# Kernel optimization log

Hardware: AMD Instinct MI355X
Metric: run time of the kernel (lower is better)

The kernel has to match this reference:

```python
import math
import jax
import jax.numpy as jnp
from jax import lax

D_MODEL = 1024
BATCH = 16
SEQ = 256
DEPTH = 4
DEC_BATCH = 4
DEC_SEQ = 4096
PAST_LEN = 512

GRID_W = 64
EPS = 1e-6
A_WIDTH = 512
A_CONV = 3
SSM_INNER = 1024
SSM_HEAD_DIM = 64
SSM_HEADS = SSM_INNER // SSM_HEAD_DIM
SSM_GROUPS = 2
SSM_STATE = 128
SSM_CONV = 3
SSM_CONV_DIM = SSM_INNER + 2 * SSM_GROUPS * SSM_STATE
CHUNK = 128
MLA_HEADS = 8
Q_LORA = 256
KV_LORA = 256
NOPE_DIM = 64
ROPE_DIM = 32
V_DIM = 64
QK_DIM = NOPE_DIM + ROPE_DIM
ROPE_BASE = 10000.0
Q_BLOCK = 128
FF_DIM = -(-8 * D_MODEL // (3 * 256)) * 256
N_BRANCH = 3
IN_SIZES = (A_WIDTH, A_WIDTH, A_WIDTH,
            SSM_INNER, SSM_CONV_DIM, SSM_HEADS,
            Q_LORA, KV_LORA, ROPE_DIM,
            N_BRANCH * D_MODEL)
IN_COLS = sum(IN_SIZES)


def rms_norm(x, w):
    xf = x.astype(jnp.float32)
    y = xf * lax.rsqrt(jnp.mean(xf * xf, axis=-1, keepdims=True) + EPS)
    return (y * w.astype(jnp.float32)).astype(x.dtype)


def split_columns(proj):
    outs, start = [], 0
    for size in IN_SIZES:
        outs.append(proj[..., start:start + size])
        start += size
    return outs


def conv3_centred(x, w):
    xp = jnp.pad(x, ((0, 0), (1, 1), (0, 0)))
    return xp[:, :-2] * w[0] + xp[:, 1:-1] * w[1] + xp[:, 2:] * w[2]


def axial_rope_tables(n_tokens):
    n_rows = n_tokens // GRID_W
    row = jnp.repeat(jnp.arange(n_rows, dtype=jnp.float32), GRID_W)
    col = jnp.tile(jnp.arange(GRID_W, dtype=jnp.float32), n_rows)
    pairs_per_axis = ROPE_DIM // 4
    inv = ROPE_BASE ** (-jnp.arange(pairs_per_axis, dtype=jnp.float32) / pairs_per_axis)
    ang = jnp.concatenate([row[:, None] * inv, col[:, None] * inv], axis=-1)
    return jnp.cos(ang), jnp.sin(ang)


def apply_rope(x, cos, sin):
    half = ROPE_DIM // 2
    x1, x2 = x[..., :half], x[..., half:]
    cos, sin = cos.astype(x.dtype), sin.astype(x.dtype)
    return jnp.concatenate([x1 * cos - x2 * sin, x1 * sin + x2 * cos], axis=-1)


def short_conv_branch(a_x, a_b, a_c, conv_w, w_out):
    return (a_b * conv3_centred(a_c * a_x, conv_w)) @ w_out


def ssd_chunked(x, dt, a, bmat, cmat, h0):
    bsz, seq = x.shape[:2]
    nc = seq // CHUNK
    hg = SSM_HEADS // SSM_GROUPS
    xg = x.reshape(bsz, nc, CHUNK, SSM_GROUPS, hg, SSM_HEAD_DIM)
    dtg = dt.reshape(bsz, nc, CHUNK, SSM_GROUPS, hg)
    bg = bmat.reshape(bsz, nc, CHUNK, SSM_GROUPS, SSM_STATE)
    cg = cmat.reshape(bsz, nc, CHUNK, SSM_GROUPS, SSM_STATE)
    cum = jnp.cumsum(dtg * a.reshape(SSM_GROUPS, hg), axis=2)
    seg = cum[:, :, :, None] - cum[:, :, None, :]
    lower = jnp.tril(jnp.ones((CHUNK, CHUNK), dtype=bool))[:, :, None, None]
    decay = jnp.exp(jnp.where(lower, seg, -jnp.inf))
    cb = jnp.einsum('bcign,bcjgn->bcijg', cg, bg)
    w_intra = decay * cb[..., None] * dtg[:, :, None]
    y_diag = jnp.einsum('bcijgh,bcjghp->bcighp', w_intra, xg)
    to_end = jnp.exp(cum[:, :, -1:] - cum) * dtg
    chunk_states = jnp.einsum('bcjgh,bcjgn,bcjghp->bcghpn', to_end, bg, xg)
    chunk_decay = jnp.exp(cum[:, :, -1])

    def step(h, inp):
        st, dec = inp
        return h * dec[..., None, None] + st, h

    h_init = h0.reshape(bsz, SSM_GROUPS, hg, SSM_HEAD_DIM, SSM_STATE)
    h_final, h_enter = lax.scan(step, h_init,
                                (jnp.moveaxis(chunk_states, 1, 0), jnp.moveaxis(chunk_decay, 1, 0)))
    h_enter = jnp.moveaxis(h_enter, 0, 1)
    y_off = jnp.einsum('bcign,bcghpn->bcighp', cg, h_enter) * jnp.exp(cum)[..., None]
    y = (y_diag + y_off).reshape(bsz, seq, SSM_HEADS, SSM_HEAD_DIM)
    return y, h_final.reshape(bsz, SSM_HEADS, SSM_HEAD_DIM, SSM_STATE)


def ssm_branch(s_z, s_xbc, s_dt, conv_w, conv_b, a_log, dt_bias, d_skip, norm_w, w_out, h0_fwd, h0_bwd):
    bsz, seq = s_z.shape[:2]
    xbc = jax.nn.silu(conv3_centred(s_xbc, conv_w) + conv_b)
    gn = SSM_GROUPS * SSM_STATE
    x = xbc[..., :SSM_INNER].reshape(bsz, seq, SSM_HEADS, SSM_HEAD_DIM).astype(jnp.float32)
    bm = xbc[..., SSM_INNER:SSM_INNER + gn].reshape(bsz, seq, SSM_GROUPS, SSM_STATE).astype(jnp.float32)
    cm = xbc[..., SSM_INNER + gn:].reshape(bsz, seq, SSM_GROUPS, SSM_STATE).astype(jnp.float32)
    dt_raw = s_dt.astype(jnp.float32)
    ys, finals = [], []
    for d, h0 in enumerate((h0_fwd, h0_bwd)):
        dt = jax.nn.softplus(dt_raw + dt_bias[d].astype(jnp.float32))
        a = -jnp.exp(a_log[d].astype(jnp.float32))
        if d == 0:
            y_d, h_d = ssd_chunked(x, dt, a, bm, cm, h0.astype(jnp.float32))
        else:
            y_d, h_d = ssd_chunked(jnp.flip(x, 1), jnp.flip(dt, 1), a, jnp.flip(bm, 1),
                                   jnp.flip(cm, 1), h0.astype(jnp.float32))
            y_d = jnp.flip(y_d, 1)
        ys.append(y_d + d_skip[d].astype(jnp.float32)[:, None] * x)
        finals.append(h_d.astype(s_z.dtype))
    y = (ys[0] + ys[1]).reshape(bsz, seq, SSM_INNER)
    y = rms_norm(y * jax.nn.silu(s_z.astype(jnp.float32)), norm_w).astype(s_z.dtype)
    return y @ w_out, finals[0], finals[1]


def block_attention(q_nope, q_rope, k_nope, k_rope, v):
    bsz, lq = q_nope.shape[:2]
    nb = lq // Q_BLOCK
    scale = 1.0 / math.sqrt(QK_DIM)

    def to_blocks(t):
        return jnp.moveaxis(t.reshape(bsz, nb, Q_BLOCK, *t.shape[2:]), 1, 0)

    def one_block(qb):
        qn, qr = qb
        s = jnp.einsum('bqhd,bkhd->bhqk', qn, k_nope) + jnp.einsum('bqhd,bkd->bhqk', qr, k_rope)
        p = jax.nn.softmax(s.astype(jnp.float32) * scale, axis=-1).astype(v.dtype)
        return jnp.einsum('bhqk,bkhd->bqhd', p, v)

    o = lax.map(one_block, (to_blocks(q_nope), to_blocks(q_rope)))
    return jnp.moveaxis(o, 0, 1).reshape(bsz, lq, MLA_HEADS * V_DIM)


def mla_branch(m_cq, m_ckv, m_kr, q_norm_w, w_uq, kv_norm_w, w_ukv, w_out, ctx_kv, rope_tabs):
    bsz, seq = m_cq.shape[:2]
    q = (rms_norm(m_cq, q_norm_w) @ w_uq).reshape(bsz, seq, MLA_HEADS, QK_DIM)
    q_nope, q_rope = q[..., :NOPE_DIM], q[..., NOPE_DIM:]
    ckv = rms_norm(m_ckv, kv_norm_w)
    if rope_tabs is None:
        ckv_all, kr_all = ckv, m_kr
    else:
        cos, sin = rope_tabs
        q_rope = apply_rope(q_rope, cos[:, None], sin[:, None])
        ckv_all = jnp.concatenate([ctx_kv[0], ckv], axis=1)
        kr_all = jnp.concatenate([ctx_kv[1], apply_rope(m_kr, cos, sin)], axis=1)
    kv = (ckv_all @ w_ukv).reshape(bsz, ckv_all.shape[1], MLA_HEADS, NOPE_DIM + V_DIM)
    out = block_attention(q_nope, q_rope, kv[..., :NOPE_DIM], kr_all, kv[..., NOPE_DIM:])
    return out @ w_out, ckv, m_kr


def trunk_layer(x, cond, p, ctx_kv, h0_fwd, h0_bwd, rope_tabs):
    mod = jax.nn.silu(cond) @ p['w_ada'] + p['b_ada']
    sh1, sc1, g1, sh2, sc2, g2 = [m[:, None, :] for m in jnp.split(mod, 6, axis=-1)]
    h = rms_norm(x, p['norm1_w']) * (1.0 + sc1) + sh1
    a_x, a_b, a_c, s_z, s_xbc, s_dt, m_cq, m_ckv, m_kr, gate_logits = split_columns(h @ p['w_in'])
    y_a = short_conv_branch(a_x, a_b, a_c, p['a_conv_w'], p['w_a_out'])
    y_b, hf, hb = ssm_branch(s_z, s_xbc, s_dt, p['ssm_conv_w'], p['ssm_conv_b'], p['ssm_a_log'],
                             p['ssm_dt_bias'], p['ssm_d'], p['ssm_norm_w'], p['w_b_out'], h0_fwd, h0_bwd)
    y_c, ckv, kr = mla_branch(m_cq, m_ckv, m_kr, p['q_norm_w'], p['w_uq'], p['kv_norm_w'],
                              p['w_ukv'], p['w_c_out'], ctx_kv, rope_tabs)
    gates = jax.nn.sigmoid(gate_logits.astype(jnp.float32)).astype(x.dtype)
    gates = gates.reshape(x.shape[0], x.shape[1], N_BRANCH, D_MODEL)
    merged = gates[..., 0, :] * y_a + gates[..., 1, :] * y_b + gates[..., 2, :] * y_c
    x = x + g1 * (merged @ p['w_o'])
    h2 = rms_norm(x, p['norm2_w']) * (1.0 + sc2) + sh2
    ff = (jax.nn.silu(h2 @ p['w_ff1']) * (h2 @ p['w_ff3'])) @ p['w_ff2']
    x = x + g2 * ff
    return x, ckv, kr, hf, hb


def setup_inputs(seed: int = 0) -> dict:
    key = jax.random.key(seed)
    ks = jax.random.split(key, 32)
    f32 = jnp.float32

    def nrm(k, shape, scale=1.0):
        return jax.random.normal(k, shape, f32) * scale

    def gain(k, shape):
        return 1.0 + 0.1 * jax.random.normal(k, shape, f32)

    dt0 = jnp.exp(jax.random.uniform(ks[13], (DEPTH, 2, SSM_HEADS), f32, math.log(1e-3), math.log(1e-1)))
    st_shape = (DEC_BATCH, DEPTH, SSM_HEADS, SSM_HEAD_DIM, SSM_STATE)
    return {
        'x_prompt': nrm(ks[0], (BATCH, SEQ, D_MODEL)),
        'x_sample': nrm(ks[1], (DEC_BATCH, DEC_SEQ, D_MODEL)),
        'c': nrm(ks[2], (DEC_BATCH, D_MODEL)),
        'cache_ckv': nrm(ks[3], (DEC_BATCH, DEPTH, PAST_LEN, KV_LORA)),
        'cache_krope': nrm(ks[4], (DEC_BATCH, DEPTH, PAST_LEN, ROPE_DIM)),
        'state_ssm_fwd': nrm(ks[5], st_shape, 0.5),
        'state_ssm_bwd': nrm(ks[6], st_shape, 0.5),
        'c_ctx': nrm(ks[7], (D_MODEL,)),
        'w_in': nrm(ks[8], (DEPTH, D_MODEL, IN_COLS), D_MODEL ** -0.5),
        'a_conv_w': nrm(ks[9], (DEPTH, A_CONV, A_WIDTH), A_CONV ** -0.5),
        'w_a_out': nrm(ks[10], (DEPTH, A_WIDTH, D_MODEL), A_WIDTH ** -0.5),
        'ssm_conv_w': nrm(ks[11], (DEPTH, SSM_CONV, SSM_CONV_DIM), SSM_CONV ** -0.5),
        'ssm_conv_b': nrm(ks[12], (DEPTH, SSM_CONV_DIM), 0.02),
        'ssm_a_log': jnp.log(jax.random.uniform(ks[14], (DEPTH, 2, SSM_HEADS), f32, 1.0, 16.0)),
        'ssm_dt_bias': dt0 + jnp.log(-jnp.expm1(-dt0)),
        'ssm_d': gain(ks[15], (DEPTH, 2, SSM_HEADS)),
        'ssm_norm_w': gain(ks[16], (DEPTH, SSM_INNER)),
        'w_b_out': nrm(ks[17], (DEPTH, SSM_INNER, D_MODEL), SSM_INNER ** -0.5),
        'q_norm_w': gain(ks[18], (DEPTH, Q_LORA)),
        'w_uq': nrm(ks[19], (DEPTH, Q_LORA, MLA_HEADS * QK_DIM), Q_LORA ** -0.5),
        'kv_norm_w': gain(ks[20], (DEPTH, KV_LORA)),
        'w_ukv': nrm(ks[21], (DEPTH, KV_LORA, MLA_HEADS * (NOPE_DIM + V_DIM)), KV_LORA ** -0.5),
        'w_c_out': nrm(ks[22], (DEPTH, MLA_HEADS * V_DIM, D_MODEL), (MLA_HEADS * V_DIM) ** -0.5),
        'w_o': nrm(ks[23], (DEPTH, D_MODEL, D_MODEL), D_MODEL ** -0.5),
        'w_ada': nrm(ks[24], (DEPTH, D_MODEL, 6 * D_MODEL), 0.5 * D_MODEL ** -0.5),
        'b_ada': nrm(ks[25], (DEPTH, 6 * D_MODEL), 0.02),
# ... rest of the reference not shown
```

## Files before the change

kernel.hip:

```cpp
#include <hip/hip_runtime.h>
#include <hip/hip_cooperative_groups.h>
#include <cstdio>
namespace cg = cooperative_groups;

#ifndef PROBE_DUP
#define PROBE_DUP 0
#endif
#ifndef USE_GSYNC
#define USE_GSYNC 0
#endif
#ifndef GEMM_MODE_PROBE
#define GEMM_MODE_PROBE 1
#endif
#ifndef MULTI
#define MULTI 0
#endif

#define DI __device__ __forceinline__
typedef unsigned short u16;
typedef unsigned int u32;
using bf16x8 = __attribute__((ext_vector_type(8))) short;
using f32x16 = __attribute__((ext_vector_type(16))) float;
using u32x4 = __attribute__((ext_vector_type(4))) unsigned;
using u32x2 = __attribute__((ext_vector_type(2))) unsigned;
// ... 193 lines not shown
  const int lr = tid >> 3, lc = (tid & 7) * 8;
  const u16* gb = Act + (size_t)lr * ldact + lc;
  const size_t sb32 = (size_t)32 * ldact;
  const int kq = K >> 4;
  const u16* gw = Wfm + ((size_t)((nrow0 >> 5) + w) * kq + ks0) * 512 + lane * 8;
  const int so = lr * 72 + lc;
  const int nk = (Kp ? Kp : K) >> 6;
  u32x4 rb[4];
  bf16x8 wa[4], wb[4];
#pragma unroll
  for (int p = 0; p < 4; ++p) rb[p] = *(const u32x4*)(gb + p * sb32);
#pragma unroll
  for (int ks = 0; ks < 4; ++ks) wa[ks] = *(const bf16x8*)(gw + ks * 512);
  __syncthreads();
#pragma unroll
  for (int p = 0; p < 4; ++p) *(u32x4*)(sB + so + 32 * 72 * p) = rb[p];
  __syncthreads();
  const int fo_b = (lane & 31) * 72 + (lane >> 5) * 8;
  auto compute = [&](int cur, bf16x8 (&wf)[4]) {
    const u16* pb = sB + cur * 128 * 72 + fo_b;
#pragma unroll
    for (int ks = 0; ks < 4; ++ks) {
#pragma unroll
      for (int j = 0; j < 4; ++j) acc[j] = MFMA(wf[ks], *(const bf16x8*)(pb + j * 32 * 72 + ks * 16), acc[j]);
    }
  };
  for (int kt = 0; kt < nk; kt += 2) {
    {
      const int k0 = (kt + 1) * 64;
#pragma unroll
      for (int p = 0; p < 4; ++p) rb[p] = *(const u32x4*)(gb + p * sb32 + k0);
#pragma unroll
      for (int ks = 0; ks < 4; ++ks) wb[ks] = *(const bf16x8*)(gw + ((kt + 1) * 4 + ks) * 512);
    }
    compute(0, wa);
#pragma unroll
    for (int p = 0; p < 4; ++p) *(u32x4*)(sB + 128 * 72 + so + 32 * 72 * p) = rb[p];
    __syncthreads();
    {
      const int kn = (kt + 2 < nk) ? kt + 2 : nk - 1;
#pragma unroll
      for (int p = 0; p < 4; ++p) rb[p] = *(const u32x4*)(gb + p * sb32 + kn * 64);
#pragma unroll
      for (int ks = 0; ks < 4; ++ks) wa[ks] = *(const bf16x8*)(gw + (kn * 4 + ks) * 512);
    }
    compute(1, wb);
    if (kt + 2 < nk) {
#pragma unroll
      for (int p = 0; p < 4; ++p) *(u32x4*)(sB + so + 32 * 72 * p) = rb[p];
    }
    __syncthreads();
  }
}
template <class F> DI void stage_bf16_w4(F f) {
  u16* sC = (u16*)smem;
  const int lane = TID() & 63, w = TID() >> 6, h = lane >> 5, c = lane & 31;
#pragma unroll
  for (int j = 0; j < 4; ++j)
#pragma unroll
    for (int g = 0; g < 4; ++g) {
      u32x2 pk; pk[0] = pk2(f(j, 4 * g), f(j, 4 * g + 1)); pk[1] = pk2(f(j, 4 * g + 2), f(j, 4 * g + 3));
      *(u32x2*)(sC + (j * 32 + c) * 136 + w * 32 + 8 * g + 4 * h) = pk;
    }
  __syncthreads();
}

template <class F> DI void stage_bf16_w4u(F f) {
  u16* sC = (u16*)smem;
  const int lane = TID() & 63, w = TID() >> 6, h = lane >> 5, c = lane & 31;
#pragma unroll
  for (int j = 0; j < 4; ++j)
#pragma unroll
    for (int g = 0; g < 2; ++g) {
      u32x2 pk; pk[0] = pk2(f(j, 4 * g), f(j, 4 * g + 1)); pk[1] = pk2(f(j, 4 * g + 2), f(j, 4 * g + 3));
      *(u32x2*)(sC + (j * 32 + c) * 72 + w * 16 + 8 * g + 4 * h) = pk;
    }
  __syncthreads();
}
DI void stage_f32_w4(f32x16 (&acc)[4]) {
  float* sC = (float*)smem;
  const int lane = TID() & 63, w = TID() >> 6, h = lane >> 5, c = lane & 31;
#pragma unroll
  for (int j = 0; j < 4; ++j)
#pragma unroll
    for (int g = 0; g < 4; ++g) {
      f4 v; v[0] = acc[j][4 * g]; v[1] = acc[j][4 * g + 1]; v[2] = acc[j][4 * g + 2]; v[3] = acc[j][4 * g + 3];
      *(f4*)(sC + (j * 32 + c) * 132 + w * 32 + 8 * g + 4 * h) = v;
    }
  __syncthreads();
}
DI void zero_acc(f32x16 (&acc)[2][2]) {
#pragma unroll
  for (int i = 0; i < 2; ++i)
#pragma unroll
    for (int j = 0; j < 2; ++j)
#pragma unroll
      for (int r = 0; r < 16; ++r) acc[i][j][r] = 0.f;
}
template <class F> DI void epi(f32x16 (&acc)[2][2], F f) {
  const int lane = TID() & 63, w = TID() >> 6, wm = w >> 1, wn = w & 1, h = lane >> 5, c = lane & 31;
#pragma unroll
  for (int i = 0; i < 2; ++i)
#pragma unroll
    for (int j = 0; j < 2; ++j)
#pragma unroll
      for (int r = 0; r < 16; ++r) f(wm * 64 + i * 32 + crow(r, h), wn * 64 + j * 32 + c, acc[i][j][r]);
// ... 210 lines not shown
    for (int i = BID() * 256 + tid; i < n4; i += nb * 256) X4[i] = (i < nc4) ? xp[i] : xs[i - nc4];
  }
  float* sm = (float*)smem;
  float* MOD = (float*)(WSP(p) + WS_MOD);
  __syncthreads();
  for (int i = tid; i < 5 * 1024; i += 256) {
    const int cb = i >> 10, k = i & 1023;
    const float cv = cb == 0 ? INP(p, I_CCTX)[k] : INP(p, I_C)[(cb - 1) * 1024 + k];
    sm[i] = silu_f(cv);
  }
  __syncthreads();
  float* red = sm + 5 * 1024;
  for (int it = BID(); it < NLAYER * 48; it += nb) {
    const int l = it / 48, n0 = (it % 48) * 128;
    const int c4 = (tid & 31) * 4, kg = tid >> 5;
    float a[5][4];
#pragma unroll
    for (int cb = 0; cb < 5; ++cb)
#pragma unroll
      for (int e = 0; e < 4; ++e) a[cb][e] = 0.f;
    const float* wsrc = INP(p, I_WADA) + (size_t)l * 1024 * 6144 + n0 + c4;
    for (int k = kg * 128; k < kg * 128 + 128; ++k) {
      const f4 wv = *(const f4*)(wsrc + (size_t)k * 6144);
#pragma unroll
      for (int cb = 0; cb < 5; ++cb) {
        const float s = sm[cb * 1024 + k];
#pragma unroll
        for (int e = 0; e < 4; ++e) a[cb][e] += s * wv[e];
      }
    }
    __syncthreads();
#pragma unroll
    for (int cb = 0; cb < 5; ++cb)
#pragma unroll
      for (int e = 0; e < 4; ++e) red[(kg * 5 + cb) * 128 + c4 + e] = a[cb][e];
    __syncthreads();
    for (int o = tid; o < 5 * 128; o += 256) {
      const int cb = o >> 7, n = o & 127;
      float s = INP(p, I_BADA)[l * 6144 + n0 + n];
#pragma unroll
      for (int g = 0; g < 8; ++g) s += red[(g * 5 + cb) * 128 + n];
      MOD[((size_t)l * 5 + cb) * 6144 + n0 + n] = s;
    }
  }
}

DI void l1_phase(const Params& p, int l) {
  u16* W = (u16*)(WSP(p) + WS_W);
  conv_matrix(INP(p, I_WIN) + (size_t)l * 1024 * INC, 1024, INC, NPROJ, W + W_IN, nullptr, 2, 0, 0);
  conv_matrix(INP(p, I_WIN) + (size_t)l * 1024 * INC + NPROJ, 1024, INC, 3072, W + W_GATE, nullptr, 2, 0, 300);
  conv_matrix(INP(p, I_F1) + (size_t)l * 1024 * FF, 1024, FF, FF, W + W_F13, nullptr, 6, 0, 64);
  conv_matrix(INP(p, I_F3) + (size_t)l * 1024 * FF, 1024, FF, FF, W + W_F13, nullptr, 6, 16, 128);
  conv_matrix(INP(p, I_F2) + (size_t)l * FF * 1024, FF, 1024, 1024, W + W_F2, nullptr, 2, 0, 192);
  conv_matrix(INP(p, I_WAO) + (size_t)l * 512 * 1024, 512, 1024, 1024, W + W_A, nullptr, 2, 0, 32);
  conv_matrix(INP(p, I_WBO) + (size_t)l * 1024 * 1024, 1024, 1024, 1024, W + W_B, INP(p, I_SNW) + l * 1024, 2, 0, 96);
  conv_matrix(INP(p, I_WUQ) + (size_t)l * 256 * 768, 256, 768, 768, W + W_UQ, INP(p, I_QNW) + l * 256, 0, 0, 160);
  conv_matrix(INP(p, I_WUKV) + (size_t)l * 256 * 1024, 256, 1024, 1024, W + W_UKV, nullptr, 0, 0, 224);
  conv_matrix(INP(p, I_WCO) + (size_t)l * 512 * 1024, 512, 1024, 1024, W + W_C, nullptr, 2, 0, 16);
  conv_matrix(INP(p, I_WO) + (size_t)l * 1024 * 1024, 1024, 1024, 1024, W + W_O, nullptr, 2, 0, 80);
  norm_phase(p, l, 0);
}

DI void l2_phase(const Params& p, int l, int& nbar) {
  const u16* H = (const u16*)(WSP(p) + WS_H);
  const u16* W = (const u16*)(WSP(p) + WS_W) + W_IN;
  u16* ACT = (u16*)(WSP(p) + WS_ACT);
  float* DT = (float*)(WSP(p) + WS_DT);
  constexpr int NT = 37;
  TILE_LOOP(160 * NT) {
    group_sync(p, nbar);
    if (idx >= 160 * NT) continue;
    int mt, nt; decode_tile(idx, NT, mt, nt);
    f32x16 acc[4];
#pragma unroll
    for (int j = 0; j < 4; ++j)
#pragma unroll
      for (int r = 0; r < 16; ++r) acc[j][r] = 0.f;
    gemm_tile_wf4(W, 1024, nt * 128, H + (size_t)mt * 128 * 1024, 1024, acc);
    const int m0 = mt * 128, n0 = nt * 128;
    if (nt == 32 || (nt == 36 && mt < 32)) {
      const int lane = TID() & 63, w = TID() >> 6, h = lane >> 5, c = lane & 31;
#pragma unroll
      for (int j = 0; j < 4; ++j)
#pragma unroll
        for (int r = 0; r < 16; ++r) {
          const int t = m0 + j * 32 + c, cc = n0 + w * 32 + crow(r, h);
          const float v = acc[j][r];
          if (cc >= C_DT && cc < C_DT + 16) DT[t * 16 + cc - C_DT] = v;
          if (cc >= C_KR && cc < NPROJ && t < TC) OUTP(p)[O_KR + ((size_t)((t >> 8) * 4 + l) * 256 + (t & 255)) * 32 + (cc - C_KR)] = v;
        }
    }
    stage_bf16_w4([&](int j, int r) { return acc[j][r]; });
    copy_out_bf16<128>(ACT + (size_t)m0 * LDA + n0, LDA, NPROJ - n0);
  }
}

DI void unpack8(const u32x4 v, float (&f)[8]) {
#pragma unroll
  for (int i = 0; i < 4; ++i) { f[2 * i] = bflo(v[i]); f[2 * i + 1] = bfhi(v[i]); }
}
DI u32x4 pack8(const float (&f)[8]) { u32x4 o; o[0] = pk2(f[0], f[1]); o[1] = pk2(f[2], f[3]); o[2] = pk2(f[4], f[5]); o[3] = pk2(f[6], f[7]); return o; }

DI void l3_phase(const Params& p, int l) {
  const u16* ACT = (const u16*)(WSP(p) + WS_ACT);
  const int tid = TID(), nb = gridDim.x;
  {
    u16* YA = (u16*)(WSP(p) + WS_YA);
    const float* cw = INP(p, I_ACW) + l * 3 * 512;
    for (int it = BID() * 256 + tid; it < T * 64; it += nb * 256) {
      const int t = it >> 6, c8 = (it & 63) * 8;
      const int pos = t < TC ? (t & 255) : ((t - TC) & 4095);
      const int L = t < TC ? 256 : 4096;
      const u16* row = ACT + (size_t)t * LDA;
      float u0[8], u1[8], u2[8], ab[8], a1[8], a2[8];
      unpack8(*(const u32x4*)(row + C_AX + c8), a1); unpack8(*(const u32x4*)(row + C_AC + c8), a2);
#pragma unroll
      for (int e = 0; e < 8; ++e) u1[e] = a1[e] * a2[e];
      if (pos > 0) {
        unpack8(*(const u32x4*)(row - LDA + C_AX + c8), a1); unpack8(*(const u32x4*)(row - LDA + C_AC + c8), a2);
#pragma unroll
        for (int e = 0; e < 8; ++e) u0[e] = a1[e] * a2[e];
      } else {
#pragma unroll
        for (int e = 0; e < 8; ++e) u0[e] = 0.f;
      }
      if (pos < L - 1) {
        unpack8(*(const u32x4*)(row + LDA + C_AX + c8), a1); unpack8(*(const u32x4*)(row + LDA + C_AC + c8), a2);
#pragma unroll
        for (int e = 0; e < 8; ++e) u2[e] = a1[e] * a2[e];
      } else {
#pragma unroll
        for (int e = 0; e < 8; ++e) u2[e] = 0.f;
      }
      unpack8(*(const u32x4*)(row + C_AB + c8), ab);
      float o[8];
#pragma unroll
      for (int e = 0; e < 8; ++e) o[e] = ab[e] * (cw[c8 + e] * u0[e] + cw[512 + c8 + e] * u1[e] + cw[1024 + c8 + e] * u2[e]);
      *(u32x4*)(YA + (size_t)t * 512 + c8) = pack8(o);
    }
  }
  {
    u16* XT = (u16*)(WSP(p) + WS_XT); u16* BCP = (u16*)(WSP(p) + WS_BCP); u16* BT = (u16*)(WSP(p) + WS_BT);
    const float* cw = INP(p, I_SCW) + l * 3 * 1536;
    const float* cbias = INP(p, I_SCB) + l * 1536;
    u16* sr = (u16*)smem;
    for (int it = BID(); it < 160 * 24; it += nb) {
// ... 463 lines not shown
    __syncthreads();
  }
  const float lt = l_run + __shfl_xor(l_run, 32);
  const float invl = 1.f / lt;
  const int tq = t0 + 32 * w + c;
#pragma unroll
  for (int vt = 0; vt < 2; ++vt)
#pragma unroll
    for (int g = 0; g < 4; ++g) {
      u32x2 pk; pk[0] = pk2(O[vt][4 * g] * invl, O[vt][4 * g + 1] * invl); pk[1] = pk2(O[vt][4 * g + 2] * invl, O[vt][4 * g + 3] * invl);
      *(u32x2*)(YC + (size_t)tq * 512 + hh * 64 + 32 * vt + 8 * g + 4 * h) = pk;
    }
}

DI void l5_phase(const Params& p, int l, int rep = 0) {
  u32* ctr = (u32*)(WSP(p) + WS_CTR) + l + 8 * rep;
  int* sitem = (int*)(smem + 73728 - 16);
  constexpr int NITEMS = 128 + 1024 + 256 + 512;
  while (true) {
    __syncthreads();
    if (TID() == 0) *sitem = (int)atomicAdd(ctr, 1u);
    __syncthreads();
    const int it = *sitem;
    if (it >= NITEMS) break;
    if (it < 128) ssd_unit(p, l, it);
    else if (it < 128 + 1280) attn_item(p, l, it - 128);
    else ssd_unit(p, l, it - 1280);
  }
}

DI void l5b_phase(const Params& p, int l) {
  u16* ACT = (u16*)(WSP(p) + WS_ACT);
  float* RB = (float*)(WSP(p) + WS_RB);
  const int lane = TID() & 63, gw = BID() * 4 + (TID() >> 6), nwv = gridDim.x * 4;
  for (int t = gw; t < T; t += nwv) {
    u16* row = ACT + (size_t)t * LDA;
    float ss = 0.f;
#pragma unroll
    for (int q = 0; q < 2; ++q) {
      const int c8 = (lane + 64 * q) * 8;
      float yf[8], yb[8], z[8], o[8];
      unpack8(*(const u32x4*)(row + C_YF + c8), yf); unpack8(*(const u32x4*)(row + C_YB + c8), yb); unpack8(*(const u32x4*)(row + C_Z + c8), z);
#pragma unroll
      for (int e = 0; e < 8; ++e) { o[e] = (yf[e] + yb[e]) * silu_f(z[e]); ss += o[e] * o[e]; }
      *(u32x4*)(row + C_YF + c8) = pack8(o);
    }
    ss = wave_sum(ss);
    if (lane == 0) RB[t] = rsqrtf(ss * (1.f / 1024.f) + EPS);
  }
}

DI int gate_col(int n) { return n < 2048 ? n : 3584 + (n - 2048); }
DI void l6a_phase(const Params& p, int l, int& nbar) {
  constexpr int NT = 24;
  TILE_LOOP(160 * NT) {
    group_sync(p, nbar);
    if (idx >= 160 * NT) continue;
    int mt, nt; decode_tile(idx, NT, mt, nt);
    const u16* W = (const u16*)(WSP(p) + WS_W) + W_GATE;
    const u16* H = (const u16*)(WSP(p) + WS_H);
    u16* ACT = (u16*)(WSP(p) + WS_ACT);
    f32x16 acc[4];
#pragma unroll
    for (int j = 0; j < 4; ++j)
#pragma unroll
      for (int r = 0; r < 16; ++r) acc[j][r] = 0.f;
    gemm_tile_wf4(W, 1024, nt * 128, H + (size_t)mt * 128 * 1024, 1024, acc);
    const int m0 = mt * 128, gc0 = gate_col(nt * 128);
    stage_bf16_w4([&](int j, int r) { return sigmoid_f(acc[j][r]); });
    copy_out_bf16<128>(ACT + (size_t)m0 * LDA + gc0, LDA, 128);
  }
}
DI void l6b_phase(const Params& p, int l, int& nbar) {
  TILE_LOOP(160 * 8) {
    group_sync(p, nbar);
    if (idx >= 160 * 8) continue;
    int mt, nt; decode_tile(idx, 8, mt, nt);
    const int m0 = mt * 128, n0 = nt * 128;
    u32 Mp[4][8];
#pragma unroll
    for (int j = 0; j < 4; ++j)
#pragma unroll
      for (int r = 0; r < 8; ++r) Mp[j][r] = 0u;
#pragma unroll 1
    for (int br = 0; br < 3; ++br) {
      const u16* W = (const u16*)(WSP(p) + WS_W);
      const u16* ACT = (const u16*)(WSP(p) + WS_ACT);
      f32x16 acc[4];
#pragma unroll
      for (int j = 0; j < 4; ++j)
#pragma unroll
        for (int r = 0; r < 16; ++r) acc[j][r] = 0.f;
      const u16* Ab; const u16* Wb; int ldab, Kb;
      if (br == 0) { Ab = (const u16*)(WSP(p) + WS_YA) + (size_t)m0 * 512; ldab = 512; Wb = W + W_A; Kb = 512; }
      else if (br == 1) { Ab = ACT + (size_t)m0 * LDA + C_YF; ldab = LDA; Wb = W + W_B; Kb = 1024; }
      else { Ab = (const u16*)(WSP(p) + WS_YC) + (size_t)m0 * 512; ldab = 512; Wb = W + W_C; Kb = 512; }
      gemm_tile_wf4(Wb, Kb, n0, Ab, ldab, acc);
      const float* RB = (const float*)(WSP(p) + WS_RB);
      const int tid3 = TID(), lane3 = tid3 & 63, w3 = tid3 >> 6;
      const int h = lane3 >> 5, c = lane3 & 31;
      const int gc0 = gate_col(br * 1024 + n0);
      u16* sG = (u16*)smem;
#pragma unroll
      for (int q = 0; q < 8; ++q) {
        const int id = tid3 + 256 * q, row = id >> 4, cc = id & 15;
        *(u32x4*)(sG + row * 136 + cc * 8) = *(const u32x4*)(ACT + (size_t)(m0 + row) * LDA + gc0 + cc * 8);
      }
      __syncthreads();
#pragma unroll
      for (int j = 0; j < 4; ++j) {
        const int ml = j * 32 + c;
        const float rb = (br == 1) ? RB[m0 + ml] : 1.f;
#pragma unroll
        for (int g = 0; g < 4; ++g) {
          const u32x2 gv = *(const u32x2*)(sG + ml * 136 + w3 * 32 + 8 * g + 4 * h);
          const float v0 = acc[j][4 * g] * rb, v1 = acc[j][4 * g + 1] * rb, v2 = acc[j][4 * g + 2] * rb, v3 = acc[j][4 * g + 3] * rb;
          Mp[j][2 * g] = pk2(bflo(Mp[j][2 * g]) + bflo(gv[0]) * v0, bfhi(Mp[j][2 * g]) + bfhi(gv[0]) * v1);
          Mp[j][2 * g + 1] = pk2(bflo(Mp[j][2 * g + 1]) + bflo(gv[1]) * v2, bfhi(Mp[j][2 * g + 1]) + bfhi(gv[1]) * v3);
        }
      }
    }
    {
      u16* MG = (u16*)(WSP(p) + WS_XT);
      u16* sC = (u16*)smem;
      const int tid4 = TID(), lane4 = tid4 & 63, w4 = tid4 >> 6;
      const int h = lane4 >> 5, c = lane4 & 31;
      __syncthreads();
#pragma unroll
      for (int j = 0; j < 4; ++j)
#pragma unroll
        for (int g = 0; g < 4; ++g) {
          u32x2 pk; pk[0] = Mp[j][2 * g]; pk[1] = Mp[j][2 * g + 1];
          *(u32x2*)(sC + (j * 32 + c) * 136 + w4 * 32 + 8 * g + 4 * h) = pk;
        }
      __syncthreads();
      copy_out_bf16<128>(MG + (size_t)m0 * 1024 + n0, 1024, 128);
    }
  }
}

DI void resid_gemm_phase(const Params& p, int l, const u16* A, int lda, const u16* Wm, int K, int gidx, int& nbar) {
  float* X = OUTP(p);
  const float* MOD = (const float*)(WSP(p) + WS_MOD) + (size_t)l * 5 * 6144 + gidx * 1024;
  constexpr int NFULL = 1024, NITEM = 1024 + 512;
  TILE_LOOP(NITEM) {
    group_sync(p, nbar);
    if (idx >= NITEM) continue;
    const bool split = idx >= NFULL;
    const int tile = split ? NFULL + ((idx - NFULL) >> 1) : idx;
    const int half = split ? ((idx - NFULL) & 1) : 0;
    const int Kp = split ? (K >> 1) : K;
    int mt, nt; decode_tile(tile, 8, mt, nt);
    const int m0 = mt * 128, n0 = nt * 128;
    f32x16 acc[4];
#pragma unroll
    for (int j = 0; j < 4; ++j)
#pragma unroll
      for (int r = 0; r < 16; ++r) acc[j][r] = 0.f;
    gemm_tile_wf4(Wm, K, n0, A + (size_t)m0 * lda + half * Kp, lda, acc, Kp, (half * Kp) >> 4);
    const float* gt = MOD + tile_cb(mt) * 6144 + n0;
    stage_f32_w4(acc);
    {
      const float* sC = (const float*)smem;
      const int tid = TID(), cc = tid & 31;
      const f4 g4 = *(const f4*)(gt + cc * 4);
#pragma unroll 4
      for (int q = 0; q < 16; ++q) {
        const int row = (tid >> 5) + 8 * q;
        const f4 v = *(const f4*)(sC + row * 132 + cc * 4);
        float* xp = X + (size_t)(m0 + row) * 1024 + n0 + cc * 4;
        if (!split) { f4 x = *(const f4*)xp; x[0] += g4[0] * v[0]; x[1] += g4[1] * v[1]; x[2] += g4[2] * v[2]; x[3] += g4[3] * v[3]; *(f4*)xp = x; }
        else { atomicAdd(xp, g4[0] * v[0]); atomicAdd(xp + 1, g4[1] * v[1]); atomicAdd(xp + 2, g4[2] * v[2]); atomicAdd(xp + 3, g4[3] * v[3]); }
      }
    }
  }
}

template <int MODE = 0>
DI void l9_phase(const Params& p, int l, int& nbar) {
  const u16* W = (const u16*)(WSP(p) + WS_W) + W_F13;
  const u16* H = (const u16*)(WSP(p) + WS_H);
  u16* ACT = (u16*)(WSP(p) + WS_ACT);
  const int lane = TID() & 63, w = TID() >> 6, wm = w >> 1, wn = w & 1, h = lane >> 5, c = lane & 31;
  constexpr int NT = 44;
  TILE_LOOP(160 * NT) {
    group_sync(p, nbar);
    if (idx >= 160 * NT) continue;
    int mt, nt; decode_tile(idx, NT, mt, nt);
    f32x16 acc[4];
#pragma unroll
    for (int j = 0; j < 4; ++j)
#pragma unroll
      for (int r = 0; r < 16; ++r) acc[j][r] = 0.f;
    gemm_tile_wf4(W, 1024, nt * 128, H + (size_t)mt * 128 * 1024, 1024, acc);
    stage_bf16_w4u([&](int j, int r) { return silu_f(acc[j][r]) * acc[j][r + 8]; });
    if (MODE == 0) copy_out_bf16<64>(ACT + (size_t)mt * 128 * LDA + C_U + nt * 64, LDA, 64);
  }
}

DI void final_phase(const Params& p) {
  float* X = OUTP(p);
  const float* nw = INP(p, I_FNW);
  const int lane = TID() & 63, gw = BID() * 4 + (TID() >> 6), nwv = gridDim.x * 4;
  for (int t = gw; t < T; t += nwv) {
    f4* xr = (f4*)(X + (size_t)t * 1024) + lane;
    f4 v[4]; float s = 0.f;
#pragma unroll
    for (int j = 0; j < 4; ++j) { v[j] = xr[64 * j]; s += v[j][0] * v[j][0] + v[j][1] * v[j][1] + v[j][2] * v[j][2] + v[j][3] * v[j][3]; }
    const float rstd = rsqrtf(wave_sum(s) * (1.f / 1024.f) + EPS);
#pragma unroll
    for (int j = 0; j < 4; ++j) {
      const f4 wv = *(const f4*)(nw + 4 * lane + 256 * j);
      f4 o; o[0] = v[j][0] * rstd * wv[0]; o[1] = v[j][1] * rstd * wv[1]; o[2] = v[j][2] * rstd * wv[2]; o[3] = v[j][3] * rstd * wv[3];
      xr[64 * j] = o;
    }
  }
}

constexpr int NPH_LAYER = 11;
constexpr int NPHASE = 1 + NLAYER * NPH_LAYER + 1;

DI void run_phase(const Params& p, int ph) {
  int nbar = 0;
  if (ph == 0) { pre_phase(p); return; }
  if (ph == NPHASE - 1) { final_phase(p); return; }
  const int l = (ph - 1) / NPH_LAYER, s = (ph - 1) % NPH_LAYER;
  const u16* W = (const u16*)(WSP(p) + WS_W);
  const u16* ACT = (const u16*)(WSP(p) + WS_ACT);
  switch (s) {
    case 0: l1_phase(p, l); break;
    case 1: l2_phase(p, l, nbar); break;
    case 2: l3_phase(p, l); break;
    case 3: l4_phase(p, l, nbar); break;
    case 4: l5_phase(p, l); break;
    case 5: l5b_phase(p, l); break;
    case 6: l6a_phase(p, l, nbar); l6b_phase(p, l, nbar); break;
    case 7: resid_gemm_phase(p, l, (const u16*)(WSP(p) + WS_XT), 1024, W + W_O, 1024, 2, nbar); break;
    case 8: norm_phase(p, l, 1); break;
    case 9: l9_phase(p, l, nbar); break;
    case 10: resid_gemm_phase(p, l, ACT + C_U, LDA, W + W_F2, FF, 5, nbar); break;
  }
}

__global__ void __launch_bounds__(256, 2) fwd_kernel(Params p) {
#if MULTI
  run_phase(p, p.ph_lo);
#else
  cg::grid_group grid = cg::this_grid();
  if (threadIdx.x == 0) xb_words = make_uint4(0u, 0u, 0u, 0u);
// ... 61 lines not shown
```

Before: 8.724 ms.

## Use 256-row GEMM tiles for input, gate and FFN-up projections

Adds a 256x128 weight-fragment GEMM tile (eight accumulators per wave) and switches the input projection, gate projection and SwiGLU up-projection phases to it, halving the number of M tiles. Each weight fragment load is now reused across twice as many activation rows, cutting global weight traffic per output. The merge phase (l6b) switches from the weight-fragment GEMM to the generic gemm_tile with a 2x2 wave layout, with its weight conversion changed to match. The larger tiles double accumulator registers and LDS use and leave fewer tiles to spread across workgroups, which risks occupancy and load balance.

```diff
diff --git a/kernel.hip b/kernel.hip
--- a/kernel.hip
+++ b/kernel.hip
@@ -269,6 +269,106 @@
     __syncthreads();
   }
 }
+
+DI void gemm_tile_wf8(const u16* Wfm, int K, int nrow0, const u16* Act, int ldact, f32x16 (&acc)[8]) {
+  u16* sB = (u16*)smem;
+  const int tid = TID(), lane = tid & 63, w = tid >> 6;
+  const int lr = tid >> 3, lc = (tid & 7) * 8;
+  const u16* gb = Act + (size_t)lr * ldact + lc;
+  const size_t sb32 = (size_t)32 * ldact;
+  const int kq = K >> 4;
+  const u16* gw = Wfm + ((size_t)((nrow0 >> 5) + w) * kq) * 512 + lane * 8;
+  const int so = lr * 72 + lc;
+  const int nk = K >> 6;
+  u32x4 rb[8];
+  bf16x8 wa[4], wb[4];
+#pragma unroll
+  for (int p = 0; p < 8; ++p) rb[p] = *(const u32x4*)(gb + p * sb32);
+#pragma unroll
+  for (int ks = 0; ks < 4; ++ks) wa[ks] = *(const bf16x8*)(gw + ks * 512);
+  __syncthreads();
+#pragma unroll
+  for (int p = 0; p < 8; ++p) *(u32x4*)(sB + so + 32 * 72 * p) = rb[p];
+  __syncthreads();
+  const int fo_b = (lane & 31) * 72 + (lane >> 5) * 8;
+  auto compute = [&](int cur, bf16x8 (&wf)[4]) {
+    const u16* pb = sB + cur * 256 * 72 + fo_b;
+#pragma unroll
+    for (int ks = 0; ks < 4; ++ks) {
+#pragma unroll
+      for (int j = 0; j < 8; ++j) acc[j] = MFMA(wf[ks], *(const bf16x8*)(pb + j * 32 * 72 + ks * 16), acc[j]);
+    }
+  };
+  for (int kt = 0; kt < nk; kt += 2) {
+    {
+      const int k0 = (kt + 1) * 64;
+#pragma unroll
+      for (int p = 0; p < 8; ++p) rb[p] = *(const u32x4*)(gb + p * sb32 + k0);
+#pragma unroll
+      for (int ks = 0; ks < 4; ++ks) wb[ks] = *(const bf16x8*)(gw + ((kt + 1) * 4 + ks) * 512);
+    }
+    compute(0, wa);
+#pragma unroll
+    for (int p = 0; p < 8; ++p) *(u32x4*)(sB + 256 * 72 + so + 32 * 72 * p) = rb[p];
+    __syncthreads();
+    {
+      const int kn = (kt + 2 < nk) ? kt + 2 : nk - 1;
+#pragma unroll
+      for (int p = 0; p < 8; ++p) rb[p] = *(const u32x4*)(gb + p * sb32 + kn * 64);
+#pragma unroll
+      for (int ks = 0; ks < 4; ++ks) wa[ks] = *(const bf16x8*)(gw + (kn * 4 + ks) * 512);
+    }
+    compute(1, wb);
+    if (kt + 2 < nk) {
+#pragma unroll
+      for (int p = 0; p < 8; ++p) *(u32x4*)(sB + so + 32 * 72 * p) = rb[p];
+    }
+    __syncthreads();
+  }
+}
+
+template <class F> DI void stage_bf16_w8(F f) {
+  u16* sC = (u16*)smem;
+  const int lane = TID() & 63, w = TID() >> 6, h = lane >> 5, c = lane & 31;
+#pragma unroll
+  for (int j = 0; j < 8; ++j)
+#pragma unroll
+    for (int g = 0; g < 4; ++g) {
+      u32x2 pk; pk[0] = pk2(f(j, 4 * g), f(j, 4 * g + 1)); pk[1] = pk2(f(j, 4 * g + 2), f(j, 4 * g + 3));
+      *(u32x2*)(sC + (j * 32 + c) * 136 + w * 32 + 8 * g + 4 * h) = pk;
+    }
+  __syncthreads();
+}
+DI void copy_out_bf16_256x128(u16* dst, size_t ld, int valid) {
+  const u16* sC = (const u16*)smem;
+  const int tid = TID();
+#pragma unroll
+  for (int q = 0; q < 16; ++q) {
+    const int id = tid + 256 * q, row = id >> 4, cc = id & 15;
+    if (cc * 8 < valid) *(u32x4*)(dst + (size_t)row * ld + cc * 8) = *(const u32x4*)(sC + row * 136 + cc * 8);
+  }
+}
+template <class F> DI void stage_bf16_w8u(F f) {
+  u16* sC = (u16*)smem;
+  const int lane = TID() & 63, w = TID() >> 6, h = lane >> 5, c = lane & 31;
+#pragma unroll
+  for (int j = 0; j < 8; ++j)
+#pragma unroll
+    for (int g = 0; g < 2; ++g) {
+      u32x2 pk; pk[0] = pk2(f(j, 4 * g), f(j, 4 * g + 1)); pk[1] = pk2(f(j, 4 * g + 2), f(j, 4 * g + 3));
+      *(u32x2*)(sC + (j * 32 + c) * 72 + w * 16 + 8 * g + 4 * h) = pk;
+    }
+  __syncthreads();
+}
+DI void copy_out_bf16_256x64(u16* dst, size_t ld) {
+  const u16* sC = (const u16*)smem;
+  const int tid = TID();
+#pragma unroll
+  for (int q = 0; q < 8; ++q) {
+    const int id = tid + 256 * q, row = id >> 3, cc = id & 7;
+    *(u32x4*)(dst + (size_t)row * ld + cc * 8) = *(const u32x4*)(sC + row * 72 + cc * 8);
+  }
+}
 template <class F> DI void stage_bf16_w4(F f) {
   u16* sC = (u16*)smem;
   const int lane = TID() & 63, w = TID() >> 6, h = lane >> 5, c = lane & 31;
@@ -585,11 +685,11 @@
   conv_matrix(INP(p, I_F1) + (size_t)l * 1024 * FF, 1024, FF, FF, W + W_F13, nullptr, 6, 0, 64);
   conv_matrix(INP(p, I_F3) + (size_t)l * 1024 * FF, 1024, FF, FF, W + W_F13, nullptr, 6, 16, 128);
   conv_matrix(INP(p, I_F2) + (size_t)l * FF * 1024, FF, 1024, 1024, W + W_F2, nullptr, 2, 0, 192);
-  conv_matrix(INP(p, I_WAO) + (size_t)l * 512 * 1024, 512, 1024, 1024, W + W_A, nullptr, 2, 0, 32);
-  conv_matrix(INP(p, I_WBO) + (size_t)l * 1024 * 1024, 1024, 1024, 1024, W + W_B, INP(p, I_SNW) + l * 1024, 2, 0, 96);
+  conv_matrix(INP(p, I_WAO) + (size_t)l * 512 * 1024, 512, 1024, 1024, W + W_A, nullptr, 0, 0, 32);
+  conv_matrix(INP(p, I_WBO) + (size_t)l * 1024 * 1024, 1024, 1024, 1024, W + W_B, INP(p, I_SNW) + l * 1024, 0, 0, 96);
   conv_matrix(INP(p, I_WUQ) + (size_t)l * 256 * 768, 256, 768, 768, W + W_UQ, INP(p, I_QNW) + l * 256, 0, 0, 160);
   conv_matrix(INP(p, I_WUKV) + (size_t)l * 256 * 1024, 256, 1024, 1024, W + W_UKV, nullptr, 0, 0, 224);
-  conv_matrix(INP(p, I_WCO) + (size_t)l * 512 * 1024, 512, 1024, 1024, W + W_C, nullptr, 2, 0, 16);
+  conv_matrix(INP(p, I_WCO) + (size_t)l * 512 * 1024, 512, 1024, 1024, W + W_C, nullptr, 0, 0, 16);
   conv_matrix(INP(p, I_WO) + (size_t)l * 1024 * 1024, 1024, 1024, 1024, W + W_O, nullptr, 2, 0, 80);
   norm_phase(p, l, 0);
 }
@@ -599,22 +699,22 @@
   const u16* W = (const u16*)(WSP(p) + WS_W) + W_IN;
   u16* ACT = (u16*)(WSP(p) + WS_ACT);
   float* DT = (float*)(WSP(p) + WS_DT);
-  constexpr int NT = 37;
-  TILE_LOOP(160 * NT) {
+  constexpr int NT = 37, MT = 80;
+  TILE_LOOP(MT * NT) {
     group_sync(p, nbar);
-    if (idx >= 160 * NT) continue;
+    if (idx >= MT * NT) continue;
     int mt, nt; decode_tile(idx, NT, mt, nt);
-    f32x16 acc[4];
-#pragma unroll
-    for (int j = 0; j < 4; ++j)
+    f32x16 acc[8];
+#pragma unroll
+    for (int j = 0; j < 8; ++j)
 #pragma unroll
       for (int r = 0; r < 16; ++r) acc[j][r] = 0.f;
-    gemm_tile_wf4(W, 1024, nt * 128, H + (size_t)mt * 128 * 1024, 1024, acc);
-    const int m0 = mt * 128, n0 = nt * 128;
-    if (nt == 32 || (nt == 36 && mt < 32)) {
+    gemm_tile_wf8(W, 1024, nt * 128, H + (size_t)mt * 256 * 1024, 1024, acc);
+    const int m0 = mt * 256, n0 = nt * 128;
+    if (nt == 32 || (nt == 36 && mt < 16)) {
       const int lane = TID() & 63, w = TID() >> 6, h = lane >> 5, c = lane & 31;
 #pragma unroll
-      for (int j = 0; j < 4; ++j)
+      for (int j = 0; j < 8; ++j)
 #pragma unroll
         for (int r = 0; r < 16; ++r) {
           const int t = m0 + j * 32 + c, cc = n0 + w * 32 + crow(r, h);
@@ -623,8 +723,8 @@
           if (cc >= C_KR && cc < NPROJ && t < TC) OUTP(p)[O_KR + ((size_t)((t >> 8) * 4 + l) * 256 + (t & 255)) * 32 + (cc - C_KR)] = v;
         }
     }
-    stage_bf16_w4([&](int j, int r) { return acc[j][r]; });
-    copy_out_bf16<128>(ACT + (size_t)m0 * LDA + n0, LDA, NPROJ - n0);
+    stage_bf16_w8([&](int j, int r) { return acc[j][r]; });
+    copy_out_bf16_256x128(ACT + (size_t)m0 * LDA + n0, LDA, NPROJ - n0);
   }
 }
 
@@ -1194,23 +1294,23 @@
 
 DI int gate_col(int n) { return n < 2048 ? n : 3584 + (n - 2048); }
 DI void l6a_phase(const Params& p, int l, int& nbar) {
-  constexpr int NT = 24;
-  TILE_LOOP(160 * NT) {
+  constexpr int NT = 24, MT = 80;
+  TILE_LOOP(MT * NT) {
     group_sync(p, nbar);
-    if (idx >= 160 * NT) continue;
+    if (idx >= MT * NT) continue;
     int mt, nt; decode_tile(idx, NT, mt, nt);
     const u16* W = (const u16*)(WSP(p) + WS_W) + W_GATE;
     const u16* H = (const u16*)(WSP(p) + WS_H);
     u16* ACT = (u16*)(WSP(p) + WS_ACT);
-    f32x16 acc[4];
-#pragma unroll
-    for (int j = 0; j < 4; ++j)
+    f32x16 acc[8];
+#pragma unroll
+    for (int j = 0; j < 8; ++j)
 #pragma unroll
       for (int r = 0; r < 16; ++r) acc[j][r] = 0.f;
-    gemm_tile_wf4(W, 1024, nt * 128, H + (size_t)mt * 128 * 1024, 1024, acc);
-    const int m0 = mt * 128, gc0 = gate_col(nt * 128);
-    stage_bf16_w4([&](int j, int r) { return sigmoid_f(acc[j][r]); });
-    copy_out_bf16<128>(ACT + (size_t)m0 * LDA + gc0, LDA, 128);
+    gemm_tile_wf8(W, 1024, nt * 128, H + (size_t)mt * 256 * 1024, 1024, acc);
+    const int m0 = mt * 256, gc0 = gate_col(nt * 128);
+    stage_bf16_w8([&](int j, int r) { return sigmoid_f(acc[j][r]); });
+    copy_out_bf16_256x128(ACT + (size_t)m0 * LDA + gc0, LDA, 128);
   }
 }
 DI void l6b_phase(const Params& p, int l, int& nbar) {
@@ -1219,28 +1319,26 @@
     if (idx >= 160 * 8) continue;
     int mt, nt; decode_tile(idx, 8, mt, nt);
     const int m0 = mt * 128, n0 = nt * 128;
-    u32 Mp[4][8];
-#pragma unroll
-    for (int j = 0; j < 4; ++j)
-#pragma unroll
-      for (int r = 0; r < 8; ++r) Mp[j][r] = 0u;
+    u32 Mp[2][2][8];
+#pragma unroll
+    for (int i = 0; i < 2; ++i)
+#pragma unroll
+      for (int j = 0; j < 2; ++j)
+#pragma unroll
+        for (int r = 0; r < 8; ++r) Mp[i][j][r] = 0u;
 #pragma unroll 1
     for (int br = 0; br < 3; ++br) {
       const u16* W = (const u16*)(WSP(p) + WS_W);
       const u16* ACT = (const u16*)(WSP(p) + WS_ACT);
-      f32x16 acc[4];
-#pragma unroll
-      for (int j = 0; j < 4; ++j)
-#pragma unroll
-        for (int r = 0; r < 16; ++r) acc[j][r] = 0.f;
+      f32x16 acc[2][2]; zero_acc(acc);
       const u16* Ab; const u16* Wb; int ldab, Kb;
-      if (br == 0) { Ab = (const u16*)(WSP(p) + WS_YA) + (size_t)m0 * 512; ldab = 512; Wb = W + W_A; Kb = 512; }
-      else if (br == 1) { Ab = ACT + (size_t)m0 * LDA + C_YF; ldab = LDA; Wb = W + W_B; Kb = 1024; }
-      else { Ab = (const u16*)(WSP(p) + WS_YC) + (size_t)m0 * 512; ldab = 512; Wb = W + W_C; Kb = 512; }
-      gemm_tile_wf4(Wb, Kb, n0, Ab, ldab, acc);
+      if (br == 0) { Ab = (const u16*)(WSP(p) + WS_YA) + (size_t)m0 * 512; ldab = 512; Wb = W + W_A + (size_t)n0 * 512; Kb = 512; }
+      else if (br == 1) { Ab = ACT + (size_t)m0 * LDA + C_YF; ldab = LDA; Wb = W + W_B + (size_t)n0 * 1024; Kb = 1024; }
+      else { Ab = (const u16*)(WSP(p) + WS_YC) + (size_t)m0 * 512; ldab = 512; Wb = W + W_C + (size_t)n0 * 512; Kb = 512; }
+      gemm_tile(Wb, Kb, Ab, ldab, Kb, acc);
       const float* RB = (const float*)(WSP(p) + WS_RB);
       const int tid3 = TID(), lane3 = tid3 & 63, w3 = tid3 >> 6;
-      const int h = lane3 >> 5, c = lane3 & 31;
+      const int wm = w3 >> 1, h = lane3 >> 5, wn = w3 & 1, c = lane3 & 31;
       const int gc0 = gate_col(br * 1024 + n0);
       u16* sG = (u16*)smem;
 #pragma unroll
@@ -1250,31 +1348,35 @@
       }
       __syncthreads();
 #pragma unroll
-      for (int j = 0; j < 4; ++j) {
-        const int ml = j * 32 + c;
+      for (int j = 0; j < 2; ++j) {
+        const int ml = wn * 64 + j * 32 + c;
         const float rb = (br == 1) ? RB[m0 + ml] : 1.f;
 #pragma unroll
-        for (int g = 0; g < 4; ++g) {
-          const u32x2 gv = *(const u32x2*)(sG + ml * 136 + w3 * 32 + 8 * g + 4 * h);
-          const float v0 = acc[j][4 * g] * rb, v1 = acc[j][4 * g + 1] * rb, v2 = acc[j][4 * g + 2] * rb, v3 = acc[j][4 * g + 3] * rb;
-          Mp[j][2 * g] = pk2(bflo(Mp[j][2 * g]) + bflo(gv[0]) * v0, bfhi(Mp[j][2 * g]) + bfhi(gv[0]) * v1);
-          Mp[j][2 * g + 1] = pk2(bflo(Mp[j][2 * g + 1]) + bflo(gv[1]) * v2, bfhi(Mp[j][2 * g + 1]) + bfhi(gv[1]) * v3);
-        }
+        for (int i = 0; i < 2; ++i)
+#pragma unroll
+          for (int g = 0; g < 4; ++g) {
+            const u32x2 gv = *(const u32x2*)(sG + ml * 136 + wm * 64 + i * 32 + 8 * g + 4 * h);
+            const float v0 = acc[i][j][4 * g] * rb, v1 = acc[i][j][4 * g + 1] * rb, v2 = acc[i][j][4 * g + 2] * rb, v3 = acc[i][j][4 * g + 3] * rb;
+            Mp[i][j][2 * g] = pk2(bflo(Mp[i][j][2 * g]) + bflo(gv[0]) * v0, bfhi(Mp[i][j][2 * g]) + bfhi(gv[0]) * v1);
+            Mp[i][j][2 * g + 1] = pk2(bflo(Mp[i][j][2 * g + 1]) + bflo(gv[1]) * v2, bfhi(Mp[i][j][2 * g + 1]) + bfhi(gv[1]) * v3);
+          }
       }
     }
     {
       u16* MG = (u16*)(WSP(p) + WS_XT);
       u16* sC = (u16*)smem;
       const int tid4 = TID(), lane4 = tid4 & 63, w4 = tid4 >> 6;
-      const int h = lane4 >> 5, c = lane4 & 31;
+      const int wm = w4 >> 1, h = lane4 >> 5, wn = w4 & 1, c = lane4 & 31;
       __syncthreads();
 #pragma unroll
-      for (int j = 0; j < 4; ++j)
-#pragma unroll
-        for (int g = 0; g < 4; ++g) {
-          u32x2 pk; pk[0] = Mp[j][2 * g]; pk[1] = Mp[j][2 * g + 1];
-          *(u32x2*)(sC + (j * 32 + c) * 136 + w4 * 32 + 8 * g + 4 * h) = pk;
-        }
+      for (int i = 0; i < 2; ++i)
+#pragma unroll
+        for (int j = 0; j < 2; ++j)
+#pragma unroll
+          for (int g = 0; g < 4; ++g) {
+            u32x2 pk; pk[0] = Mp[i][j][2 * g]; pk[1] = Mp[i][j][2 * g + 1];
+            *(u32x2*)(sC + (wn * 64 + j * 32 + c) * 136 + wm * 64 + i * 32 + 8 * g + 4 * h) = pk;
+          }
       __syncthreads();
       copy_out_bf16<128>(MG + (size_t)m0 * 1024 + n0, 1024, 128);
     }
@@ -1323,20 +1425,19 @@
   const u16* W = (const u16*)(WSP(p) + WS_W) + W_F13;
   const u16* H = (const u16*)(WSP(p) + WS_H);
   u16* ACT = (u16*)(WSP(p) + WS_ACT);
-  const int lane = TID() & 63, w = TID() >> 6, wm = w >> 1, wn = w & 1, h = lane >> 5, c = lane & 31;
-  constexpr int NT = 44;
-  TILE_LOOP(160 * NT) {
+  constexpr int NT = 44, MT = 80;
+  TILE_LOOP(MT * NT) {
     group_sync(p, nbar);
-    if (idx >= 160 * NT) continue;
+    if (idx >= MT * NT) continue;
     int mt, nt; decode_tile(idx, NT, mt, nt);
-    f32x16 acc[4];
-#pragma unroll
-    for (int j = 0; j < 4; ++j)
+    f32x16 acc[8];
+#pragma unroll
+    for (int j = 0; j < 8; ++j)
 #pragma unroll
       for (int r = 0; r < 16; ++r) acc[j][r] = 0.f;
-    gemm_tile_wf4(W, 1024, nt * 128, H + (size_t)mt * 128 * 1024, 1024, acc);
-    stage_bf16_w4u([&](int j, int r) { return silu_f(acc[j][r]) * acc[j][r + 8]; });
-    if (MODE == 0) copy_out_bf16<64>(ACT + (size_t)mt * 128 * LDA + C_U + nt * 64, LDA, 64);
+    gemm_tile_wf8(W, 1024, nt * 128, H + (size_t)mt * 256 * 1024, 1024, acc);
+    stage_bf16_w8u([&](int j, int r) { return silu_f(acc[j][r]) * acc[j][r + 8]; });
+    if (MODE == 0) copy_out_bf16_256x64(ACT + (size_t)mt * 256 * LDA + C_U + nt * 64, LDA);
   }
 }
 
```

Measured after the change: 8.402 ms. 3.7% less time.
